# Optimization experiments

Hardware: AMD Instinct MI355X
Metric: run time of the kernel (lower is better)

The kernel has to match this reference:

```python
import jax, jax.numpy as jnp
from jax import lax
import numpy as np


D_MODEL = 1024
BATCH = 8
SEQ = 4096
DEPTH = 2

NSA_HEADS = 8
NSA_GROUPS = 2
NSA_HPG = NSA_HEADS // NSA_GROUPS
NSA_DK = 64
CMP_LEN = 32
CMP_STRIDE = 16
CMP_HID = 256
SLC_BLOCK = 64
SLC_TOPN = 16
WINDOW = 512
Q_BLOCK = 128
SGU_CHUNK = 128
SGU_GROUPS = 4
SGU_WIDTH = 512
SGU_GROUP_DIM = SGU_WIDTH // SGU_GROUPS
RWKV_HEADS = 8
RWKV_HEAD_DIM = 64
RWKV_WIDTH = RWKV_HEADS * RWKV_HEAD_DIM
DECAY_LORA = 64
AAA_LORA = 64
MV_LORA = 32
GATE_LORA = 128
N_BRANCH = 3
BRANCH_WIDTH = 512
D_FF = 2816
MACARON_WEIGHT = 0.5
RMS_EPS = 1e-6
LN_EPS = 1e-5
LNX_EPS = 64e-5
NEG_INF = -1e30
FORCE_SCORE = 1e4

NSA_SPLITS = (NSA_HEADS * NSA_DK,) + (NSA_GROUPS * NSA_DK,) * 6 + (3 * NSA_HEADS,)
RWKV_SPLITS = (RWKV_WIDTH,) * 3 + (DECAY_LORA, AAA_LORA, GATE_LORA)
RWKV_COLS = sum(RWKV_SPLITS)
IN_SPLITS = (sum(NSA_SPLITS), 2 * SGU_WIDTH, RWKV_COLS, N_BRANCH * D_MODEL)
IN_COLS = sum(IN_SPLITS)


def _split(z, sizes):
    return jnp.split(z, np.cumsum(sizes)[:-1].tolist(), axis=-1)


def rms_norm(x, g):
    xf = x.astype(jnp.float32)
    y = xf * lax.rsqrt(jnp.mean(jnp.square(xf), -1, keepdims=True) + RMS_EPS)
    return (y * g).astype(x.dtype)


def layer_norm(x, g, b):
    xf = x.astype(jnp.float32)
    mu = xf.mean(-1, keepdims=True)
    var = jnp.mean(jnp.square(xf - mu), -1, keepdims=True)
    return ((xf - mu) * lax.rsqrt(var + LN_EPS) * g + b).astype(x.dtype)


def _pre(x, g, m):
    return rms_norm(x, g) * (1 + m[:, 1][:, None]) + m[:, 0][:, None]


def _swiglu(h, w_in, w_out):
    w_gate, w_up = w_in[:, :D_FF], w_in[:, D_FF:]
    return (jax.nn.silu(h @ w_gate) * (h @ w_up)) @ w_out


def _alibi_slopes():
    h = np.arange(1, NSA_HEADS + 1, dtype=np.float32)
    return jnp.asarray(2.0 ** (-8.0 * h / NSA_HEADS), jnp.float32).reshape(NSA_GROUPS, NSA_HPG)


def _masked_softmax(s, valid):
    s = jnp.where(valid, s, NEG_INF)
    return jnp.where(valid, jax.nn.softmax(s, axis=-1), 0.0)


def _selection_map(n_cmp, n_slc):
    rs, rc = SLC_BLOCK // CMP_STRIDE, CMP_LEN // CMP_STRIDE
    j = np.arange(n_slc)[:, None, None]
    i = np.broadcast_to(rs * j - np.arange(rs)[None, :, None] - np.arange(rc)[None, None, :], (n_slc, rs, rc))
    jj = np.broadcast_to(j, i.shape)
    ok = (i >= 0) & (i < n_cmp)
    m = np.zeros((n_cmp, n_slc), np.float32)
    np.add.at(m, (i[ok], jj[ok]), 1.0)
    return jnp.asarray(m)


def _compress(blk, pe, w1, w2):
    B, n, L, G, DK = blk.shape
    blk = (blk + pe[:, None, :]).transpose(0, 1, 3, 2, 4).reshape(B, n, G, L * DK)
    return jax.nn.silu(blk @ w1) @ w2


def nsa_mixer(p, k_w1, k_w2, k_pe, v_w1, v_w2, v_pe):
    B, S, _ = p.shape
    G, HPG, DK = NSA_GROUPS, NSA_HPG, NSA_DK
    f32 = jnp.float32
    q, kc, vc, ks, vs, kw, vw, gt = _split(p, NSA_SPLITS)
    q = (q * NSA_DK ** -0.5).reshape(B, S, G, HPG, DK)
    kc, vc, ks, vs, kw, vw = [z.reshape(B, S, G, DK) for z in (kc, vc, ks, vs, kw, vw)]
    gt = jax.nn.sigmoid(gt.astype(f32)).reshape(B, S, G, HPG, 3)
    n_cmp = (S - CMP_LEN) // CMP_STRIDE + 1
    cmp_idx = np.arange(n_cmp)[:, None] * CMP_STRIDE + np.arange(CMP_LEN)[None, :]
    kc = _compress(kc[:, cmp_idx], k_pe, k_w1, k_w2)
    vc = _compress(vc[:, cmp_idx], v_pe, v_w1, v_w2)
    cmp_end = jnp.asarray(cmp_idx[:, -1], jnp.int32)
    n_slc = S // SLC_BLOCK
    n_top = min(SLC_TOPN, n_slc)
    sel_map = _selection_map(n_cmp, n_slc)
    ks = ks.reshape(B, n_slc, SLC_BLOCK, G, DK).transpose(0, 3, 1, 2, 4)
    vs = vs.reshape(B, n_slc, SLC_BLOCK, G, DK).transpose(0, 3, 1, 2, 4)
    pad = ((0, 0), (WINDOW, 0), (0, 0), (0, 0))
    kw, vw = jnp.pad(kw, pad), jnp.pad(vw, pad)
    slopes = _alibi_slopes()
    b_ix = jnp.arange(B)[:, None, None, None]
    g_ix = jnp.arange(G)[None, :, None, None]
    slc_ids = jnp.arange(n_slc, dtype=jnp.int32)
    n_qb = S // Q_BLOCK

    def to_blocks(z):
        return jnp.moveaxis(z.reshape((B, n_qb, Q_BLOCK) + z.shape[2:]), 1, 0)

    def one_block(args):
        qb, gb, s0 = args
        t = s0 + jnp.arange(Q_BLOCK, dtype=jnp.int32)
        d_c = (t[:, None] - cmp_end[None, :]).astype(f32)
        s_c = jnp.einsum('bqghd,bngd->bghqn', qb, kc, preferred_element_type=f32)
        p_c = _masked_softmax(s_c - slopes[:, :, None, None] * d_c, d_c >= 0)
        o_c = jnp.einsum('bghqn,bngd->bqghd', p_c.astype(vc.dtype), vc, preferred_element_type=f32)
        imp = jnp.einsum('bghqn,nj->bgqj', p_c, sel_map)
        cur = (t // SLC_BLOCK)[:, None]
        forced = (slc_ids == 0) | (slc_ids == cur) | (slc_ids == cur - 1)
        live = slc_ids * SLC_BLOCK <= t[:, None]
        imp = jnp.where(forced, FORCE_SCORE, jnp.where(live, imp, NEG_INF))
        _, sel = lax.top_k(imp, n_top)
        k_sel = ks[b_ix, g_ix, sel].reshape(B, G, Q_BLOCK, n_top * SLC_BLOCK, DK)
        v_sel = vs[b_ix, g_ix, sel].reshape(B, G, Q_BLOCK, n_top * SLC_BLOCK, DK)
        pos_s = (sel[..., None] * SLC_BLOCK + jnp.arange(SLC_BLOCK, dtype=jnp.int32)).reshape(B, G, Q_BLOCK, n_top * SLC_BLOCK)
        d_s = (t[:, None] - pos_s).astype(f32)[:, :, None]
        s_s = jnp.einsum('bqghd,bgqkd->bghqk', qb, k_sel, preferred_element_type=f32)
        p_s = _masked_softmax(s_s - slopes[:, :, None, None] * d_s, d_s >= 0)
        o_s = jnp.einsum('bghqk,bgqkd->bqghd', p_s.astype(v_sel.dtype), v_sel, preferred_element_type=f32)
        k_win = lax.dynamic_slice_in_dim(kw, s0, WINDOW + Q_BLOCK, axis=1)
        v_win = lax.dynamic_slice_in_dim(vw, s0, WINDOW + Q_BLOCK, axis=1)
        pos_w = s0 - WINDOW + jnp.arange(WINDOW + Q_BLOCK, dtype=jnp.int32)
        d_w = t[:, None] - pos_w[None, :]
        valid_w = (d_w >= 0) & (d_w < WINDOW) & (pos_w[None, :] >= 0)
        s_w = jnp.einsum('bqghd,bkgd->bghqk', qb, k_win, preferred_element_type=f32)
        p_w = _masked_softmax(s_w - slopes[:, :, None, None] * d_w.astype(f32), valid_w)
        o_w = jnp.einsum('bghqk,bkgd->bqghd', p_w.astype(v_win.dtype), v_win, preferred_element_type=f32)
        o = gb[..., 0:1] * o_c + gb[..., 1:2] * o_s + gb[..., 2:3] * o_w
        return o.reshape(B, Q_BLOCK, NSA_HEADS * NSA_DK).astype(p.dtype)

    starts = jnp.arange(n_qb, dtype=jnp.int32) * Q_BLOCK
    out = lax.map(one_block, (to_blocks(q), to_blocks(gt), starts))
    return jnp.moveaxis(out, 0, 1).reshape(B, S, NSA_HEADS * NSA_DK)


def sgu_mixer(p, ln_g, ln_b, w_s, b_s):
    B, S, _ = p.shape
    u, v = jnp.split(jax.nn.gelu(p), 2, axis=-1)
    v = layer_norm(v, ln_g, ln_b)
    v = v.reshape(B, S // SGU_CHUNK, SGU_CHUNK, SGU_GROUPS, SGU_GROUP_DIM)
    causal = jnp.tril(jnp.ones((SGU_CHUNK, SGU_CHUNK), dtype=bool))
    w = jnp.where(causal, w_s, 0).astype(v.dtype)
    s = jnp.einsum('gts,bnsgc->bntgc', w, v) + b_s.T[:, :, None]
    return u * s.reshape(B, S, SGU_WIDTH)


def rwkv7_mixer(p, mu, w0, w2, a0, a2, g2, k_k, k_a, r_k, lnx_g, lnx_b, v_first, v_res):
    B, S, _ = p.shape
    H, N = RWKV_HEADS, RWKV_HEAD_DIM
    f32 = jnp.float32
    p_prev = jnp.pad(p, ((0, 0), (1, 0), (0, 0)))[:, :-1]
    p = p + (p_prev - p) * mu
    r, k, v, wd, ad, gd = _split(p, RWKV_SPLITS)
    w = -jax.nn.softplus(-(w0 + jnp.tanh(wd) @ w2)) - 0.5
    a = jax.nn.sigmoid(a0 + ad @ a2)
    g = jax.nn.sigmoid(gd) @ g2
    if v_res is None:
        v_first = v
    else:
        v0, v1, v2 = v_res
        v = v + (v_first - v) * jax.nn.sigmoid(v0 + (v @ v1) @ v2)

    def heads(z):
        return z.astype(f32).reshape(B, S, H, N)

    kk = heads(k * k_k)
    kk = kk / jnp.maximum(jnp.linalg.norm(kk, axis=-1, keepdims=True), 1e-12)
    k = k * (1 + (a - 1) * k_a)
    rh, kh, vh, ah = heads(r), heads(k), heads(v), heads(a)
    decay = jnp.exp(-jnp.exp(heads(w)))
    xs = tuple(jnp.moveaxis(z, 1, 0) for z in (rh, decay, kh, vh, -kk, kk * ah))

    def step(state, inp):
        r_t, w_t, k_t, v_t, a_t, b_t = inp
        sa = jnp.einsum('bhij,bhj->bhi', state, a_t)
        state = state * w_t[:, :, None, :] + sa[..., None] * b_t[:, :, None, :] + v_t[..., None] * k_t[:, :, None, :]
        return state, jnp.einsum('bhij,bhj->bhi', state, r_t)

    _, y = lax.scan(step, jnp.zeros((B, H, N, N), f32), xs)
    y = jnp.moveaxis(y, 0, 1)
    mean = y.mean(-1, keepdims=True)
    var = jnp.mean(jnp.square(y - mean), -1, keepdims=True)
    y = ((y - mean) * lax.rsqrt(var + LNX_EPS)).reshape(B, S, RWKV_WIDTH) * lnx_g + lnx_b
    bonus = (jnp.sum(rh * kh * r_k, -1, keepdims=True) * vh).reshape(B, S, RWKV_WIDTH)
    y = (y + bonus) * g
    return y.astype(p.dtype), v_first


def setup_inputs(seed: int = 0) -> dict:
    key = jax.random.key(seed)
    ks = iter(jax.random.split(key, 40))
    L, D = DEPTH, D_MODEL

    def nrm(shape, s):
        return s * jax.random.normal(next(ks), shape, jnp.float32)

    return {
        'x': nrm((BATCH, SEQ, D), 1.0),
        'c': nrm((BATCH, D), 1.0),
        'ada_w': nrm((L, D, 9 * D), 0.5 * D ** -0.5),
        'ada_b': nrm((L, 9 * D), 0.02),
        'pre_g': 1.0 + nrm((L, 3, D), 0.1),
        'post_g': 1.0 + nrm((L, 3, D), 0.1),
        'ffn_w_in': nrm((L, 2, D, 2 * D_FF), D ** -0.5),
# ... rest of the reference not shown
```

## Files before the change

### kernel.hip

```cpp
#include <hip/hip_runtime.h>
#include <hip/hip_cooperative_groups.h>
#include <cstdio>
#include <cstdint>
namespace cg = cooperative_groups;

#ifndef COOP
#define COOP 1
#endif

typedef unsigned short u16;
using bf16x8 = __attribute__((ext_vector_type(8))) short;
using f32x4 = __attribute__((ext_vector_type(4))) float;

constexpr int T = 32768, D = 1024, SEQ = 4096, DFF = 2816;
constexpr int PS1 = 2072, PS2 = 3328;
constexpr int MIXC = 7192, MIXN = 4120;
constexpr size_t OFF_P1 = 0;
constexpr size_t OFF_P2 = OFF_P1 + (size_t)T * PS1 * 2;
constexpr size_t OFF_H = OFF_P2 + (size_t)T * PS2 * 2;
constexpr size_t OFF_WMIX = OFF_H + (size_t)T * 1024 * 2;
constexpr size_t OFF_WG = OFF_WMIX + (size_t)4224 * 1024 * 2;
constexpr size_t OFF_WB = OFF_WG + (size_t)3072 * 1024 * 2;
constexpr size_t OFF_WO = OFF_WB + (size_t)3 * 1024 * 512 * 2;
constexpr size_t OFF_W1 = OFF_WO + (size_t)1024 * 1024 * 2;
constexpr size_t OFF_WIN = OFF_W1 + (size_t)2 * 256 * 2048 * 2;
constexpr size_t OFF_WOUT = OFF_WIN + (size_t)5632 * 1024 * 2;
constexpr size_t OFF_VFIRST = OFF_WOUT + (size_t)1024 * 2816 * 2;
constexpr size_t OFF_VT = OFF_VFIRST + (size_t)T * 512 * 2;
constexpr size_t OFF_MOD = OFF_VT + (size_t)2 * 8 * 2 * 64 * 4096 * 2;
constexpr size_t OFF_PB = OFF_MOD + (size_t)2 * 8 * 9216 * 4;
constexpr size_t OFF_HID = OFF_PB + (size_t)1024 * 1792 * 2;
constexpr size_t OFF_KC = OFF_HID + (size_t)2 * 4096 * 256 * 2;
constexpr size_t OFF_VC = OFF_KC + (size_t)8 * 2 * 256 * 64 * 2;
constexpr size_t OFF_LV = OFF_VC + (size_t)8 * 2 * 64 * 256 * 2;
constexpr size_t OFF_CNT = OFF_LV + (size_t)T * 32 * 4;
constexpr size_t OFF_WL = OFF_CNT + 4096;
constexpr int WL_W2 = 0, WL_A2 = 512 * 64, WL_G2 = 2 * 512 * 64, WL_V1 = WL_G2 + 512 * 128, WL_V2 = WL_V1 + 64 * 512, WL_END = WL_V2 + 512 * 64;
constexpr size_t WS_END = OFF_WL + (size_t)WL_END * 2;
constexpr size_t OFF_ACT = OFF_P1;
constexpr size_t OFF_YF = OFF_ACT + (size_t)T * DFF * 2;
constexpr size_t OFF_H2 = OFF_P2;
constexpr size_t OFF_MERGED = OFF_P2;
constexpr size_t OFF_YM = OFF_MERGED + (size_t)T * 1024 * 2;
constexpr size_t OFF_YC = OFF_H;

constexpr int SMEM_BYTES = 73728;

struct Params { const float* in[35]; float* out; char* ws; };

__device__ __forceinline__ int tidx() { int t = __builtin_amdgcn_workitem_id_x(); asm volatile("" : "+v"(t)); return t; }
__device__ __forceinline__ void gbar(unsigned* cnt, unsigned target) {
  asm volatile("s_waitcnt vmcnt(0) lgkmcnt(0)" ::: "memory");
  __syncthreads();
  if (tidx() == 0) {
    __builtin_amdgcn_fence(__ATOMIC_RELEASE, "agent");
    asm volatile("s_waitcnt vmcnt(0)" ::: "memory");
    __hip_atomic_fetch_add(cnt, 1u, __ATOMIC_RELAXED, __HIP_MEMORY_SCOPE_AGENT);
    while (__hip_atomic_load(cnt, __ATOMIC_RELAXED, __HIP_MEMORY_SCOPE_AGENT) < target) __builtin_amdgcn_s_sleep(1);
    __builtin_amdgcn_fence(__ATOMIC_ACQUIRE, "agent");
    asm volatile("s_waitcnt vmcnt(0)" ::: "memory");
  }
  __syncthreads();
}
__device__ __forceinline__ float dpp_sum16(float v) {
  v += __int_as_float(__builtin_amdgcn_update_dpp(0, __float_as_int(v), 0xB1, 0xF, 0xF, true));
  v += __int_as_float(__builtin_amdgcn_update_dpp(0, __float_as_int(v), 0x4E, 0xF, 0xF, true));
  v += __int_as_float(__builtin_amdgcn_update_dpp(0, __float_as_int(v), 0x141, 0xF, 0xF, true));
  v += __int_as_float(__builtin_amdgcn_update_dpp(0, __float_as_int(v), 0x140, 0xF, 0xF, true));
  return v;
}
__device__ __forceinline__ float bf2f(u16 u) { return __uint_as_float(((unsigned)u) << 16); }
__device__ __forceinline__ u16 f2bf(float f) { __bf16 r = (__bf16)f; return *(u16*)&r; }
typedef __attribute__((ext_vector_type(2))) float f2_t;
typedef __attribute__((ext_vector_type(2))) __bf16 b2_t;
__device__ __forceinline__ unsigned pack2(float a, float b) { f2_t v = {a, b}; b2_t r = __builtin_convertvector(v, b2_t); return *(unsigned*)&r; }
__device__ __forceinline__ float sigmoidf_(float x) { return 1.f / (1.f + __expf(-x)); }
__device__ __forceinline__ float siluf_(float x) { return x / (1.f + __expf(-x)); }
__device__ __forceinline__ float geluf_(float x) { float u = 0.7978845608028654f * (x + 0.044715f * x * x * x); return x / (1.f + __expf(-2.f * u)); }
__device__ __forceinline__ float tanhf_(float x) { return 1.f - 2.f / (1.f + __expf(2.f * x)); }
__device__ __forceinline__ float wave_sum(float v) {
#pragma unroll
  for (int o = 32; o >= 1; o >>= 1) v += __shfl_xor(v, o);
  return v;
}
__device__ __forceinline__ f32x4 mfma16(bf16x8 a, bf16x8 b, f32x4 c) { return __builtin_amdgcn_mfma_f32_16x16x32_bf16(a, b, c, 0, 0, 0); }

__device__ __forceinline__ void conv_w(const float* src, int ld, int K, u16* dst, int NR, int nvalid, int coff, int kind, char* smem, int kvalid = 1 << 30) {
  float* tl = (float*)smem;
  const int tid = tidx();
  const int ktn = K >> 6, ntile = (NR >> 6) * ktn;
  for (int tix = blockIdx.x; tix < ntile; tix += gridDim.x) {
    const int R0 = (tix / ktn) << 6, k0 = (tix % ktn) << 6;
    const int c = tid & 63, kq = tid >> 6;
    const int R = R0 + c;
    int sc; bool ok;
    if (kind == 0) { sc = coff + R; ok = R < nvalid; }
    else { int ntl = R >> 7, w = (R >> 6) & 1, n = (R >> 4) & 3, r = R & 15; sc = ((n >= 2) ? DFF : 0) + ntl * 64 + w * 32 + (n & 1) * 16 + r; ok = true; }
#pragma unroll 4
    for (int i = 0; i < 16; ++i) {
      int k = k0 + kq * 16 + i;
      tl[c * 65 + kq * 16 + i] = (ok && k < kvalid) ? src[(size_t)k * ld + sc] : 0.f;
    }
    __syncthreads();
    {
      const int r = tid >> 2, ks = tid & 3;
      const float* s = tl + r * 65 + ks * 16;
      uint4 o0, o1;
      o0.x = pack2(s[0], s[1]); o0.y = pack2(s[2], s[3]); o0.z = pack2(s[4], s[5]); o0.w = pack2(s[6], s[7]);
      o1.x = pack2(s[8], s[9]); o1.y = pack2(s[10], s[11]); o1.z = pack2(s[12], s[13]); o1.w = pack2(s[14], s[15]);
      uint4* dp = (uint4*)(dst + (size_t)(R0 + r) * K + k0 + ks * 16);
      dp[0] = o0; dp[1] = o1;
    }
    __syncthreads();
  }
}

__device__ __forceinline__ void conv_ffn(const Params& p, int l, int f, char* smem) {
  conv_w(p.in[6] + (size_t)(l * 2 + f) * D * (2 * DFF), 2 * DFF, D, (u16*)(p.ws + OFF_WIN), 5632, 5632, 0, 1, smem);
  conv_w(p.in[7] + (size_t)(l * 2 + f) * DFF * D, D, DFF, (u16*)(p.ws + OFF_WOUT), 1024, 1024, 0, 0, smem);
}
__device__ __forceinline__ void conv_mix(const Params& p, int l, char* smem) {
  const float* mw = p.in[8] + (size_t)l * D * MIXC;
  conv_w(mw, MIXC, D, (u16*)(p.ws + OFF_WMIX), 4224, MIXN, 0, 0, smem);
  conv_w(mw, MIXC, D, (u16*)(p.ws + OFF_WG), 3072, 3072, MIXN, 0, smem);
  for (int i = 0; i < 3; ++i)
    conv_w(p.in[9] + (size_t)(l * 3 + i) * 512 * D, D, 512, (u16*)(p.ws + OFF_WB) + (size_t)i * 1024 * 512, 1024, 1024, 0, 0, smem);
  conv_w(p.in[10] + (size_t)l * D * D, D, D, (u16*)(p.ws + OFF_WO), 1024, 1024, 0, 0, smem);
  conv_w(p.in[11] + (size_t)l * 2048 * 256, 256, 2048, (u16*)(p.ws + OFF_W1), 256, 256, 0, 0, smem);
  conv_w(p.in[14] + (size_t)l * 2048 * 256, 256, 2048, (u16*)(p.ws + OFF_W1) + (size_t)256 * 2048, 256, 256, 0, 0, smem);
  u16* WL = (u16*)(p.ws + OFF_WL);
  conv_w(p.in[23] + (size_t)l * 64 * 512, 512, 64, WL + WL_W2, 512, 512, 0, 0, smem);
  conv_w(p.in[25] + (size_t)l * 64 * 512, 512, 64, WL + WL_A2, 512, 512, 0, 0, smem);
  conv_w(p.in[26] + (size_t)l * 128 * 512, 512, 128, WL + WL_G2, 512, 512, 0, 0, smem);
  if (l > 0) {
    conv_w(p.in[33], 32, 512, WL + WL_V1, 64, 32, 0, 0, smem);
    conv_w(p.in[34], 512, 64, WL + WL_V2, 512, 512, 0, 0, smem, 32);
  }
}

__device__ __forceinline__ void phase_mod(const Params& p, char* smem) {
  float* cond = (float*)smem;
  float* red = cond + 8192;
  const int tid = tidx();
  float* MOD = (float*)(p.ws + OFF_MOD);
  for (int item = blockIdx.x; item < 288; item += gridDim.x) {
    for (int e = tid; e < 8192; e += 256) cond[e] = siluf_(p.in[1][e]);
    __syncthreads();
    const int l = item / 144, n0 = (item % 144) * 64, col = n0 + (tid & 63), kq = tid >> 6;
    float acc[8];
#pragma unroll
    for (int b = 0; b < 8; ++b) acc[b] = 0.f;
    const float* w = p.in[2] + (size_t)l * D * 9216 + col;
#pragma unroll 4
    for (int k = kq * 256; k < kq * 256 + 256; ++k) {
      float wv = w[(size_t)k * 9216];
#pragma unroll
      for (int b = 0; b < 8; ++b) acc[b] += cond[b * 1024 + k] * wv;
    }
#pragma unroll
    for (int b = 0; b < 8; ++b) red[(kq * 8 + b) * 64 + (tid & 63)] = acc[b];
    __syncthreads();
    for (int e = tid; e < 512; e += 256) {
      int b = e >> 6, c = e & 63;
      float s = red[(0 * 8 + b) * 64 + c] + red[(1 * 8 + b) * 64 + c] + red[(2 * 8 + b) * 64 + c] + red[(3 * 8 + b) * 64 + c];
      MOD[(size_t)(l * 8 + b) * 9216 + n0 + c] = s + p.in[3][(size_t)l * 9216 + n0 + c];
    }
    __syncthreads();
  }
}

__device__ __forceinline__ void phase_norm(const float* xin, float* xout, const u16* y, const float* postg, const float* gate, float wgt,
                           const float* preg, const float* shift, const float* scale, u16* h) {
  const int lane = tidx() & 63, wid = tidx() >> 6;
  for (int row = blockIdx.x * 4 + wid; row < T; row += gridDim.x * 4) {
    const int b = row >> 12;
    float4 xv[4];
#pragma unroll
    for (int i = 0; i < 4; ++i) xv[i] = *(const float4*)(xin + (size_t)row * D + i * 256 + lane * 4);
    if (y) {
      float yv[4][4]; float ss = 0.f;
#pragma unroll
      for (int i = 0; i < 4; ++i) {
        uint2 u = *(const uint2*)(y + (size_t)row * D + i * 256 + lane * 4);
        yv[i][0] = bf2f((u16)(u.x & 0xffff)); yv[i][1] = bf2f((u16)(u.x >> 16));
        yv[i][2] = bf2f((u16)(u.y & 0xffff)); yv[i][3] = bf2f((u16)(u.y >> 16));
        ss += yv[i][0] * yv[i][0] + yv[i][1] * yv[i][1] + yv[i][2] * yv[i][2] + yv[i][3] * yv[i][3];
      }
      ss = wave_sum(ss);
      const float rs = rsqrtf(ss * (1.f / 1024.f) + 1e-6f) * wgt;
#pragma unroll
      for (int i = 0; i < 4; ++i) {
        const int c = i * 256 + lane * 4;
        float4 g = *(const float4*)(gate + (size_t)b * 9216 + c);
        float4 pg = *(const float4*)(postg + c);
        xv[i].x += g.x * yv[i][0] * rs * pg.x; xv[i].y += g.y * yv[i][1] * rs * pg.y;
        xv[i].z += g.z * yv[i][2] * rs * pg.z; xv[i].w += g.w * yv[i][3] * rs * pg.w;
      }
    }
    if (xout) {
#pragma unroll
      for (int i = 0; i < 4; ++i) *(float4*)(xout + (size_t)row * D + i * 256 + lane * 4) = xv[i];
    }
    if (h) {
      float ss = 0.f;
#pragma unroll
      for (int i = 0; i < 4; ++i) ss += xv[i].x * xv[i].x + xv[i].y * xv[i].y + xv[i].z * xv[i].z + xv[i].w * xv[i].w;
      ss = wave_sum(ss);
      const float rs = rsqrtf(ss * (1.f / 1024.f) + 1e-6f);
#pragma unroll
      for (int i = 0; i < 4; ++i) {
        const int c = i * 256 + lane * 4;
        float4 pg = *(const float4*)(preg + c);
        float4 sh = *(const float4*)(shift + (size_t)b * 9216 + c);
        float4 sc = *(const float4*)(scale + (size_t)b * 9216 + c);
        uint2 o;
        o.x = pack2(xv[i].x * rs * pg.x * (1.f + sc.x) + sh.x, xv[i].y * rs * pg.y * (1.f + sc.y) + sh.y);
        o.y = pack2(xv[i].z * rs * pg.z * (1.f + sc.z) + sh.z, xv[i].w * rs * pg.w * (1.f + sc.w) + sh.w);
        *(uint2*)(h + (size_t)row * D + c) = o;
      }
    }
  }
}

template <int NS, class FA, class FB>
__device__ __forceinline__ void gemm_loop(f32x4 (&acc)[4][NS], const FA& fa, const FB& fb, int K, u16* sm) {
  constexpr int BN = 32 * NS;
  constexpr int NBV = BN / 32;
  const int tid = tidx(), lane = tid & 63, wid = tid >> 6, wr = wid >> 1, wc = wid & 1, fr = lane & 15, fq = lane >> 4;
  u16* As = sm; u16* Bs = sm + 2 * 128 * 64;
  uint4 ra0[4], rb0[NBV], ra1[4], rb1[NBV];
  const int nt = K >> 6;
  const int lrow = tid >> 3, lk = (tid & 7) * 8;
  const int lsw = lrow * 64 + (((tid & 7) ^ ((lrow >> 1) & 7)) << 3);
  const int c0 = (fq ^ ((fr >> 1) & 7)) << 3, c1 = c0 ^ 32;
#define G_LOAD(RA, RB, KT) { const int kb_ = (KT) << 6; \
    _Pragma("unroll") for (int i = 0; i < 4; ++i) RA[i] = fa(lrow + 32 * i, kb_ + lk); \
    _Pragma("unroll") for (int i = 0; i < NBV; ++i) RB[i] = fb(lrow + 32 * i, kb_ + lk); }
#define G_STORE(RA, RB, BUF) { u16* Aw_ = As + (BUF) * 128 * 64 + lsw; u16* Bw_ = Bs + (BUF) * BN * 64 + lsw; \
    _Pragma("unroll") for (int i = 0; i < 4; ++i) *(uint4*)(Aw_ + i * 32 * 64) = RA[i]; \
    _Pragma("unroll") for (int i = 0; i < NBV; ++i) *(uint4*)(Bw_ + i * 32 * 64) = RB[i]; }
#define G_COMPUTE(BUF) { const u16* Ab = As + (BUF) * 128 * 64 + (wr * 64 + fr) * 64; \
    const u16* Bb = Bs + (BUF) * BN * 64 + (wc * 16 * NS + fr) * 64; \
    _Pragma("unroll") for (int ks = 0; ks < 2; ++ks) { bf16x8 a[4], b[NS]; const int co = ks ? c1 : c0; \
      _Pragma("unroll") for (int m = 0; m < 4; ++m) a[m] = *(const bf16x8*)(Ab + m * 16 * 64 + co); \
      _Pragma("unroll") for (int n = 0; n < NS; ++n) b[n] = *(const bf16x8*)(Bb + n * 16 * 64 + co); \
      __builtin_amdgcn_s_setprio(1); \
      _Pragma("unroll") for (int m = 0; m < 4; ++m) _Pragma("unroll") for (int n = 0; n < NS; ++n) acc[m][n] = mfma16(a[m], b[n], acc[m][n]); \
      __builtin_amdgcn_s_setprio(0); } }
  G_LOAD(ra0, rb0, 0)
  if (nt > 1) G_LOAD(ra1, rb1, 1)
  G_STORE(ra0, rb0, 0)
  __syncthreads();
#pragma unroll 1
  for (int kt = 0; kt < nt; kt += 2) {
    if (kt + 2 < nt) G_LOAD(ra0, rb0, kt + 2)
    G_COMPUTE(0)
    if (kt + 1 < nt) G_STORE(ra1, rb1, 1)
    __syncthreads();
    if (kt + 1 >= nt) break;
    if (kt + 3 < nt) G_LOAD(ra1, rb1, kt + 3)
    G_COMPUTE(1)
    if (kt + 2 < nt) G_STORE(ra0, rb0, 0)
    __syncthreads();
  }
#undef G_LOAD
#undef G_STORE
#undef G_COMPUTE
}

template <int NS>
__device__ __forceinline__ void gemm_loop_dma(f32x4 (&acc)[4][NS], const u16* Ab, int lda, const u16* Bb, int ldb, int K, u16* sm) {
  constexpr int BN = 32 * NS;
  constexpr int NBV = BN / 32;
  const int tid = tidx(), lane = tid & 63, wid = tid >> 6, wr = wid >> 1, wc = wid & 1, fr = lane & 15, fq = lane >> 4;
  u16* As = sm; u16* Bs = sm + 2 * 128 * 64;
  const int nt = K >> 6;
  const int lrow = tid >> 3;
  const int gk = (((tid & 7) ^ ((lrow >> 1) & 7)) << 3);
  const int c0 = (fq ^ ((fr >> 1) & 7)) << 3, c1 = c0 ^ 32;
  const u16* ga = Ab + (size_t)lrow * lda + gk;
  const u16* gb = Bb + (size_t)lrow * ldb + gk;
#define D_ISSUE(KT, BUF) { const int kb_ = (KT) << 6; \
    _Pragma("unroll") for (int i = 0; i < 4; ++i) \
      __builtin_amdgcn_global_load_lds((const unsigned*)(ga + (size_t)(32 * i) * lda + kb_), (unsigned*)(As + (BUF) * 128 * 64 + (tid + 256 * i) * 8), 16, 0, 0); \
    _Pragma("unroll") for (int i = 0; i < NBV; ++i) \
      __builtin_amdgcn_global_load_lds((const unsigned*)(gb + (size_t)(32 * i) * ldb + kb_), (unsigned*)(Bs + (BUF) * BN * 64 + (tid + 256 * i) * 8), 16, 0, 0); }
#define D_COMPUTE(BUF) { const u16* Ap = As + (BUF) * 128 * 64 + (wr * 64 + fr) * 64; \
    const u16* Bp = Bs + (BUF) * BN * 64 + (wc * 16 * NS + fr) * 64; \
    _Pragma("unroll") for (int ks = 0; ks < 2; ++ks) { bf16x8 a[4], b[NS]; const int co = ks ? c1 : c0; \
      _Pragma("unroll") for (int m = 0; m < 4; ++m) a[m] = *(const bf16x8*)(Ap + m * 16 * 64 + co); \
      _Pragma("unroll") for (int n = 0; n < NS; ++n) b[n] = *(const bf16x8*)(Bp + n * 16 * 64 + co); \
      __builtin_amdgcn_s_setprio(1); \
      _Pragma("unroll") for (int m = 0; m < 4; ++m) _Pragma("unroll") for (int n = 0; n < NS; ++n) acc[m][n] = mfma16(a[m], b[n], acc[m][n]); \
      __builtin_amdgcn_s_setprio(0); } }
  D_ISSUE(0, 0)
#pragma unroll 1
  for (int kt = 0; kt < nt; kt += 2) {
    __syncthreads();
    if (kt + 1 < nt) D_ISSUE(kt + 1, 1)
    D_COMPUTE(0)
    if (kt + 1 >= nt) break;
    __syncthreads();
    if (kt + 2 < nt) D_ISSUE(kt + 2, 0)
    D_COMPUTE(1)
  }
  __syncthreads();
#undef D_ISSUE
#undef D_COMPUTE
}

__device__ __forceinline__ bool tile_map(int it, int NT, int& mt, int& nt) {
  const int g = gridDim.x;
  if ((g & 7) == 0) {
    const int xcd = blockIdx.x & 7, bx = blockIdx.x >> 3, nbx = g >> 3;
    const int lid = bx + it * nbx;
    if (lid >= 32 * NT) return false;
    const int grp = lid / (8 * NT), rem = lid - grp * 8 * NT;
    nt = rem >> 3; mt = xcd * 32 + grp * 8 + (rem & 7);
    return true;
  } else {
    const int id = blockIdx.x + it * g;
    if (id >= 256 * NT) return false;
    nt = id % NT; mt = id / NT;
    return true;
  }
}

#define ZERO_ACC(acc, NSV) _Pragma("unroll") for (int m_ = 0; m_ < 4; ++m_) _Pragma("unroll") for (int n_ = 0; n_ < NSV; ++n_) acc[m_][n_] = f32x4{0.f, 0.f, 0.f, 0.f};

__device__ __forceinline__ void phase_ffn_in(const Params& p, char* smem) {
  const u16* H = (const u16*)(p.ws + OFF_H); const u16* W = (const u16*)(p.ws + OFF_WIN); u16* ACT = (u16*)(p.ws + OFF_ACT);
  const int lane = tidx() & 63, wid = tidx() >> 6, wr = wid >> 1, wc = wid & 1, fr = lane & 15, fq = lane >> 4;
  int mt, nt;
  for (int it = 0; tile_map(it, 44, mt, nt); ++it) {
    const int m0 = mt * 128, n0 = nt * 128;
    f32x4 acc[4][4]; ZERO_ACC(acc, 4)
    gemm_loop_dma<4>(acc, H + (size_t)m0 * 1024, 1024, W + (size_t)n0 * 1024, 1024, 1024, (u16*)smem);
#pragma unroll
    for (int m = 0; m < 4; ++m)
#pragma unroll
      for (int n = 0; n < 2; ++n) {
        const int col = nt * 64 + wc * 32 + n * 16 + fr;
        const int r0 = m0 + wr * 64 + m * 16 + fq * 4;
#pragma unroll
        for (int j = 0; j < 4; ++j) ACT[(size_t)(r0 + j) * DFF + col] = f2bf(siluf_(acc[m][n][j]) * acc[m][n + 2][j]);
      }
  }
}

__device__ __forceinline__ void phase_gemm_plain(const u16* A, int lda, const u16* Bt, int K, u16* C, char* smem) {
  const int lane = tidx() & 63, wid = tidx() >> 6, wr = wid >> 1, wc = wid & 1, fr = lane & 15, fq = lane >> 4;
  int mt, nt;
  for (int it = 0; tile_map(it, 8, mt, nt); ++it) {
    const int m0 = mt * 128, n0 = nt * 128;
    f32x4 acc[4][4]; ZERO_ACC(acc, 4)
    gemm_loop_dma<4>(acc, A + (size_t)m0 * lda, lda, Bt + (size_t)n0 * K, K, K, (u16*)smem);
#pragma unroll
    for (int m = 0; m < 4; ++m)
#pragma unroll
      for (int n = 0; n < 4; ++n) {
        const int col = n0 + wc * 64 + n * 16 + fr;
        const int r0 = m0 + wr * 64 + m * 16 + fq * 4;
#pragma unroll
// ... 703 lines not shown
#define MINIT (-1e20f)
template <int MODE, bool FULL>
__device__ __forceinline__ void attn_scores(f32x4 (&st)[4][2], const u16* kbase, int kstride, int key0, const bf16x8 (&qf)[2][2],
                                            const float (&slope)[2], int t, bool selbit, int c16, int q4) {
  const float fb = (float)(key0 + q4 * 4 - t);
#pragma unroll
  for (int mk = 0; mk < 4; ++mk) {
    const u16* kp = kbase + (size_t)(mk * 16 + c16) * kstride + q4 * 8;
    const bf16x8 k0 = *(const bf16x8*)kp, k1 = *(const bf16x8*)(kp + 32);
#pragma unroll
    for (int nq = 0; nq < 2; ++nq) {
      f32x4 a = {0.f, 0.f, 0.f, 0.f};
      a = mfma16(k0, qf[nq][0], a);
      a = mfma16(k1, qf[nq][1], a);
      if (FULL) {
        const float c0 = slope[nq] * fb;
#pragma unroll
        for (int j = 0; j < 4; ++j) {
          const float v = a[j] + (c0 + slope[nq] * (float)(mk * 16 + j));
          a[j] = (MODE == 1) ? (selbit ? v : NEGV) : v;
        }
      } else {
#pragma unroll
        for (int j = 0; j < 4; ++j) {
          const int key = key0 + mk * 16 + q4 * 4 + j;
          int dist; bool valid;
          if (MODE == 0) { dist = t - (16 * key + 31); valid = dist >= 0; }
          else if (MODE == 1) { dist = t - key; valid = (dist >= 0) && selbit; }
          else { dist = t - key; valid = (dist >= 0) && (dist < 512); }
          a[j] = valid ? (a[j] - slope[nq] * (float)dist) : NEGV;
        }
      }
      st[mk][nq] = a;
    }
  }
}

template <int MODE, bool FULL>
__device__ __forceinline__ void attn_tile(AttnState& S, const u16* kbase, int kstride, const u16* vtbase, int vstride, int key0,
                                          const bf16x8 (&qf)[2][2], const float (&slope)[2], int t, bool selbit, int c16, int q4) {
  f32x4 st[4][2];
  attn_scores<MODE, FULL>(st, kbase, kstride, key0, qf, slope, t, selbit, c16, q4);
  __builtin_amdgcn_sched_barrier(0);
#pragma unroll
  for (int nq = 0; nq < 2; ++nq) {
    float mx = fmaxf(fmaxf(st[0][nq][0], st[0][nq][1]), fmaxf(st[0][nq][2], st[0][nq][3]));
#pragma unroll
    for (int mk = 1; mk < 4; ++mk) mx = fmaxf(mx, fmaxf(fmaxf(st[mk][nq][0], st[mk][nq][1]), fmaxf(st[mk][nq][2], st[mk][nq][3])));
    mx = fmaxf(mx, __shfl_xor(mx, 16)); mx = fmaxf(mx, __shfl_xor(mx, 32));
    const float mnew = fmaxf(S.m[nq], mx);
    const float alpha = __builtin_amdgcn_exp2f(S.m[nq] - mnew);
    S.m[nq] = mnew;
    float ls = S.ls[nq] * alpha;
#pragma unroll
    for (int md = 0; md < 4; ++md) { S.ot[md][nq][0] *= alpha; S.ot[md][nq][1] *= alpha; S.ot[md][nq][2] *= alpha; S.ot[md][nq][3] *= alpha; }
#pragma unroll
    for (int mk = 0; mk < 4; ++mk)
#pragma unroll
      for (int j = 0; j < 4; ++j) {
        const float pv = __builtin_amdgcn_exp2f(st[mk][nq][j] - mnew);
        st[mk][nq][j] = pv; ls += pv;
      }
    S.ls[nq] = ls;
  }
#pragma unroll
  for (int s2 = 0; s2 < 2; ++s2) {
    __builtin_amdgcn_sched_barrier(0);
    bf16x8 pb[2];
#pragma unroll
    for (int nq = 0; nq < 2; ++nq) {
      uint4 u;
      u.x = pack2(st[2 * s2][nq][0], st[2 * s2][nq][1]); u.y = pack2(st[2 * s2][nq][2], st[2 * s2][nq][3]);
      u.z = pack2(st[2 * s2 + 1][nq][0], st[2 * s2 + 1][nq][1]); u.w = pack2(st[2 * s2 + 1][nq][2], st[2 * s2 + 1][nq][3]);
      pb[nq] = *(bf16x8*)&u;
    }
#pragma unroll
    for (int md = 0; md < 4; ++md) {
      const bf16x8 vf = *(const bf16x8*)(vtbase + (size_t)(md * 16 + c16) * vstride + s2 * 32 + q4 * 8);
#pragma unroll
      for (int nq = 0; nq < 2; ++nq) S.ot[md][nq] = mfma16(vf, pb[nq], S.ot[md][nq]);
    }
  }
}

__device__ __forceinline__ void attn_reset(AttnState& S) {
#pragma unroll
  for (int nq = 0; nq < 2; ++nq) { S.m[nq] = MINIT; S.ls[nq] = 0.f;
#pragma unroll
    for (int md = 0; md < 4; ++md) S.ot[md][nq] = f32x4{0.f, 0.f, 0.f, 0.f}; }
}
__device__ __forceinline__ void attn_fold(AttnState& S, float* oacc, const u16* gp, int br, float (&invl)[2], int lane) {
#pragma unroll
  for (int nq = 0; nq < 2; ++nq) {
    float l = S.ls[nq];
    l += __shfl_xor(l, 16); l += __shfl_xor(l, 32);
    const float inv = (l > 0.f) ? 1.f / l : 0.f;
    invl[nq] = inv;
    const float f = bf2f(gp[nq * 6 + br]) * inv;
#pragma unroll
    for (int md = 0; md < 4; ++md)
#pragma unroll
      for (int j = 0; j < 4; ++j) {
        float* a = oacc + ((md * 2 + nq) * 4 + j) * 64 + lane;
        const float v = f * S.ot[md][nq][j];
        if (br == 0) *a = v; else *a += v;
      }
  }
}

__device__ __forceinline__ void phase_nsa(const Params& p, char* smem, unsigned* queue) {
  u16* P1 = (u16*)(p.ws + OFF_P1);
  const u16* KC = (const u16*)(p.ws + OFF_KC); const u16* VC = (const u16*)(p.ws + OFF_VC); const u16* VT = (const u16*)(p.ws + OFF_VT);
  const int tid = tidx(), lane = tid & 63, wid = tid >> 6;
  const int c16 = lane & 15, q4 = lane >> 4, tq = lane & 7;
  float* ps = (float*)smem + wid * 2048;
  float* oacc = (float*)(smem + 32768) + wid * 2048;
  int* qslot = (int*)(smem + 65536);
#pragma unroll 1
  for (;;) {
    if (tid == 0) *qslot = (int)atomicAdd(queue, 1u);
    __syncthreads();
    const int it = *qslot;
    if (it >= 2048) break;
    const int bg = it & 15;
    const int tqd = 127 - (it >> 4);
    const int b = bg >> 1, g = bg & 1;
    const int t0 = (tqd * 4 + wid) * 8;
    const int tok0 = b * 4096 + t0;
    const int t = t0 + tq;
    const int cur = t0 >> 6;
#pragma unroll
    for (int i = 0; i < 8; ++i) *(float4*)(ps + i * 256 + lane * 4) = float4{0.f, 0.f, 0.f, 0.f};
    bf16x8 qf[2][2]; float slope[2];
    const u16* gp = P1 + (size_t)(tok0 + tq) * PS1 + 1024 + (g * 4 + (c16 >> 3)) * 3;
#pragma unroll
    for (int nq = 0; nq < 2; ++nq) {
      const int hh = nq * 2 + (c16 >> 3);
      const u16* rp = P1 + (size_t)(tok0 + tq) * PS1;
      qf[nq][0] = *(const bf16x8*)(rp + (g * 4 + hh) * 64 + q4 * 8);
      qf[nq][1] = *(const bf16x8*)(rp + (g * 4 + hh) * 64 + 32 + q4 * 8);
      slope[nq] = exp2f(-(float)(g * 4 + hh + 1)) * 1.4426950408889634f;
    }
    AttnState S;
    float invl[2];
    const u16* kcb = KC + (size_t)(b * 2 + g) * 256 * 64;
    const u16* vcb = VC + (size_t)(b * 2 + g) * 64 * 256;
    int ntc = 0;
    if (t0 + 7 >= 31) ntc = (((t0 + 7 - 31) >> 4) >> 6) + 1;
    attn_reset(S);
#pragma unroll 1
    for (int kt = 0; kt < ntc; ++kt) attn_tile<0, false>(S, kcb + (size_t)kt * 64 * 64, 64, vcb + kt * 64, 256, kt * 64, qf, slope, t, true, c16, q4);
    attn_fold(S, oacc, gp, 0, invl, lane);
#pragma unroll 1
    for (int kt = 0; kt < ntc; ++kt) {
      f32x4 st[4][2];
      attn_scores<0, false>(st, kcb + (size_t)kt * 64 * 64, 64, kt * 64, qf, slope, t, true, c16, q4);
#pragma unroll
      for (int mk = 0; mk < 4; ++mk) {
        f32x4 hs;
#pragma unroll
        for (int j = 0; j < 4; ++j) {
          const float a0 = st[mk][0][j], a1 = st[mk][1][j];
          const float p0 = __builtin_amdgcn_exp2f(a0 - S.m[0]) * invl[0];
          const float p1 = __builtin_amdgcn_exp2f(a1 - S.m[1]) * invl[1];
          float v = p0 + p1;
          v += __shfl_xor(v, 8);
          hs[j] = v;
        }
        if (c16 < 8) *(f32x4*)(ps + c16 * 256 + kt * 64 + mk * 16 + q4 * 4) = hs;
      }
    }
    __syncthreads();
    unsigned long long selm = 0ull, un = 0ull;
#pragma unroll 1
    for (int tqq = 0; tqq < 8; ++tqq) {
      const float* pr = ps + tqq * 256;
      float imp = pr[4 * lane];
      if (lane > 0) imp += pr[4 * lane - 4] + 2.f * (pr[4 * lane - 3] + pr[4 * lane - 2] + pr[4 * lane - 1]);
      const bool forced = (lane == 0) || (lane == cur) || (lane == cur - 1);
      const bool live = lane <= cur;
      const float val = forced ? 1e4f : (live ? imp : NEGV);
      int rank = 0;
#pragma unroll 8
      for (int i = 0; i < 64; ++i) {
        const float vi = __uint_as_float(__builtin_amdgcn_readlane(__float_as_uint(val), i));
        rank += ((vi > val) || (vi == val && i < lane)) ? 1 : 0;
      }
      const unsigned long long bal = __ballot((rank < 16) && live);
      if (tq == tqq) selm = bal;
      un |= bal;
    }
    __syncthreads();
    attn_reset(S);
    {
      const u16* vtb = VT + (size_t)((0 * 8 + b) * 2 + g) * 64 * 4096;
#pragma unroll 1
      for (int j = 0; j <= cur; ++j) {
        if (!((un >> j) & 1ull)) continue;
        const bool sb = (selm >> j) & 1ull;
        const u16* kb_ = P1 + (size_t)(b * 4096 + j * 64) * PS1 + 768 + g * 64;
        if (j < cur) attn_tile<1, true>(S, kb_, PS1, vtb + j * 64, 4096, j * 64, qf, slope, t, sb, c16, q4);
        else attn_tile<1, false>(S, kb_, PS1, vtb + j * 64, 4096, j * 64, qf, slope, t, sb, c16, q4);
      }
    }
    attn_fold(S, oacc, gp, 1, invl, lane);
    attn_reset(S);
    {
      const u16* vtb = VT + (size_t)((1 * 8 + b) * 2 + g) * 64 * 4096;
      int j0 = t0 - 511; if (j0 < 0) j0 = 0; j0 >>= 6;
#pragma unroll 1
      for (int j = j0; j <= cur; ++j) {
        const u16* kb_ = P1 + (size_t)(b * 4096 + j * 64) * PS1 + 896 + g * 64;
        const bool full = (j < cur) && (j * 64 >= t0 + 7 - 511);
        if (full) attn_tile<2, true>(S, kb_, PS1, vtb + j * 64, 4096, j * 64, qf, slope, t, true, c16, q4);
        else attn_tile<2, false>(S, kb_, PS1, vtb + j * 64, 4096, j * 64, qf, slope, t, true, c16, q4);
      }
    }
    attn_fold(S, oacc, gp, 2, invl, lane);
#pragma unroll
    for (int nq = 0; nq < 2; ++nq) {
      const int hh = nq * 2 + (c16 >> 3);
      u16* rp = P1 + (size_t)(tok0 + tq) * PS1 + (g * 4 + hh) * 64;
#pragma unroll
      for (int md = 0; md < 4; ++md) {
        const float* a = oacc + ((md * 2 + nq) * 4) * 64 + lane;
        uint2 o; o.x = pack2(a[0], a[64]); o.y = pack2(a[128], a[192]);
        *(uint2*)(rp + md * 16 + q4 * 4) = o;
      }
    }
  }
}

__device__ __forceinline__ const float* modp(const Params& p, int l, int sub, int kind) {
  return (const float*)(p.ws + OFF_MOD) + (size_t)l * 8 * 9216 + sub * 3072 + kind * 1024;
}

__device__ __forceinline__ void run_phase(const Params& p, int ph, char* smem) {
  char* ws = p.ws;
  if (ph == 0) {
    if (blockIdx.x == 0) { unsigned* c = (unsigned*)(ws + OFF_CNT); for (int e = tidx(); e < 1024; e += 256) c[e] = 0u; }
    phase_mod(p, smem);
  }
  int l = 0, s = -1;
  if (ph >= 2) { l = (ph - 2) / 14; s = (ph - 2) % 14; }
  const float* preg = p.in[4] + (size_t)l * 3 * 1024; const float* postg = p.in[5] + (size_t)l * 3 * 1024;
  const bool is_norm = (ph == 1) || s == 2 || s == 10 || s == 13;
  if (is_norm) {
    const float* xin = p.out; float* xout = p.out; const u16* y = nullptr; const float* pg = nullptr; const float* gate = nullptr; float wgt = 0.f;
    const float* prg = nullptr; const float* sh = nullptr; const float* sc = nullptr; u16* h = (u16*)(ws + OFF_H);
    if (ph == 1) { xin = p.in[0]; prg = p.in[4]; sh = modp(p, 0, 0, 0); sc = modp(p, 0, 0, 1); }
    else if (s == 2) { y = (const u16*)(ws + OFF_YF); pg = postg; gate = modp(p, l, 0, 2); wgt = 0.5f; prg = preg + 1024; sh = modp(p, l, 1, 0); sc = modp(p, l, 1, 1); }
    else if (s == 10) { y = (const u16*)(ws + OFF_YM); pg = postg + 1024; gate = modp(p, l, 1, 2); wgt = 1.0f; prg = preg + 2048; sh = modp(p, l, 2, 0); sc = modp(p, l, 2, 1); }
    else { y = (const u16*)(ws + OFF_YF); pg = postg + 2048; gate = modp(p, l, 2, 2); wgt = 0.5f;
      if (l == 0) { prg = p.in[4] + 3 * 1024; sh = modp(p, 1, 0, 0); sc = modp(p, 1, 0, 1); } else { h = nullptr; } }
    phase_norm(xin, xout, y, pg, gate, wgt, prg, sh, sc, h);
  }
  {
    int cl = -1, cf = 0;
    if (ph == 0) { cl = 0; cf = 0; } else if (s == 2) { cl = l; cf = 1; } else if (s == 13 && l == 0) { cl = 1; cf = 0; }
    if (cl >= 0) conv_ffn(p, cl, cf, smem);
    if (cl >= 0 && cf == 0) conv_mix(p, cl, smem);
  }
  if (s == 0 || s == 11) phase_ffn_in(p, smem);
  if (s == 1 || s == 12 || s == 9) {
    const bool o = (s == 9);
    phase_gemm_plain((const u16*)(ws + (o ? OFF_MERGED : OFF_ACT)), o ? 1024 : DFF, (const u16*)(ws + (o ? OFF_WO : OFF_WOUT)), o ? 1024 : DFF,
                     (u16*)(ws + (o ? OFF_YM : OFF_YF)), smem);
  }
  if (s == 3) phase_inproj(p, smem);
  if (s == 4) { phase_prep1(p, l); phase_sgu(p, l, smem); phase_cmp1(p, l, smem); }
  if (s == 5) { phase_prep2m(p, l, smem); phase_cmp2(p, l); }
  if (s == 6) {
    const int nb = gridDim.x;
    const int sid = (nb >= 512) ? (((int)blockIdx.x & 1) ? -1 : ((int)blockIdx.x >> 1)) : (int)blockIdx.x;
    const int sstride = (nb >= 512) ? (nb >> 1) : nb;
    if (sid >= 0) {
      __builtin_amdgcn_s_setprio(3);
      for (int it = sid; it < 256; it += sstride) scan_item(p, it, smem);
      __builtin_amdgcn_s_setprio(0);
    }
    phase_nsa(p, smem, (unsigned*)(ws + OFF_CNT) + 64 + l * 64);
  }
  if (s == 7) phase_postm(p, l, smem);
  if (s == 8) phase_merge(p, smem);
}

constexpr int NPHASE = 30;

#if COOP
typedef const float* __attribute__((address_space(4))) const* kargp_t;
template <int PH>
__device__ __forceinline__ void run_seq(char* smem, cg::grid_group& grid) {
  if constexpr (PH < NPHASE) {
    {
      kargp_t ka = (kargp_t)__builtin_amdgcn_kernarg_segment_ptr();
      asm volatile("" : "+s"(ka));
      Params q;
#pragma unroll
      for (int i = 0; i < 35; ++i) q.in[i] = ka[i];
      q.out = (float*)ka[35];
      q.ws = (char*)ka[36];
      run_phase(q, PH, smem);
    }
    if constexpr (PH == 0) grid.sync();
    else if constexpr (PH + 1 < NPHASE) {
      kargp_t kb = (kargp_t)__builtin_amdgcn_kernarg_segment_ptr();
      asm volatile("" : "+s"(kb));
      gbar((unsigned*)((char*)kb[36] + OFF_CNT), (unsigned)PH * gridDim.x);
    }
    run_seq<PH + 1>(smem, grid);
  }
}

__global__ void __launch_bounds__(256, 2) mega(Params p) {
  __shared__ __attribute__((aligned(16))) char smem[SMEM_BYTES];
  cg::grid_group grid = cg::this_grid();
  run_seq<0>(smem, grid);
}
#endif

template <int PH>
__global__ void __launch_bounds__(256, 2) kph(Params p) {
  __shared__ __attribute__((aligned(16))) char smem[SMEM_BYTES];
  run_phase(p, PH, smem);
}

template <int PH>
static void launch_seq(const Params& p, int grid, hipStream_t stream) {
  if constexpr (PH < NPHASE) {
    kph<PH><<<grid, 256, 0, stream>>>(p);
    launch_seq<PH + 1>(p, grid, stream);
  }
}

extern "C" void kernel_launch(void* const* d_in, const int* in_sizes, int n_in, void* d_out, int out_size, void* d_ws, size_t ws_size,
                              hipStream_t stream) {
  static int grid_blocks = 0;
  if (!grid_blocks) {
    int dev = 0, cus = 0, per_cu = 0;
    hipGetDevice(&dev);
    hipDeviceGetAttribute(&cus, hipDeviceAttributeMultiprocessorCount, dev);
    #if COOP
    hipOccupancyMaxActiveBlocksPerMultiprocessor(&per_cu, mega, 256, 0);
#else
    per_cu = 2;
#endif
    if (per_cu > 2) per_cu = 2;
    if (per_cu < 1) per_cu = 1;
    grid_blocks = cus * per_cu;
  }
  Params p{};
  for (int i = 0; i < 35; ++i) p.in[i] = (const float*)d_in[i];
  p.out = (float*)d_out;
  p.ws = (char*)d_ws;
#if COOP
  void* args[] = {&p};
  hipError_t e = hipLaunchCooperativeKernel((void*)mega, dim3(grid_blocks), dim3(256), args, 0, stream);
  if (e != hipSuccess) fprintf(stderr, "cooperative launch failed: %s (grid %d)\n", hipGetErrorString(e), grid_blocks);
#else
  launch_seq<0>(p, grid_blocks, stream);
#endif
}
```

Measured before the change: 9.350 ms.

## Replace flat grid barrier with hierarchical per-XCD two-level barrier

Swaps the single global atomic counter barrier between phases for a two-level barrier. Blocks first arrive on a per-XCD counter, and only the last arriver of each XCD touches a top-level counter before releasing its XCD through a generation flag. This cuts contention on one cross-die atomic across all blocks. It adds a setup step after phase 0 that counts blocks per XCD, plus a memset of the barrier area before each launch, and it relies on the XCC_ID hardware register for block placement.

```diff
diff --git a/kernel.hip b/kernel.hip
--- a/kernel.hip
+++ b/kernel.hip
@@ -36,7 +36,9 @@
 constexpr size_t OFF_CNT = OFF_LV + (size_t)T * 32 * 4;
 constexpr size_t OFF_WL = OFF_CNT + 4096;
 constexpr int WL_W2 = 0, WL_A2 = 512 * 64, WL_G2 = 2 * 512 * 64, WL_V1 = WL_G2 + 512 * 128, WL_V2 = WL_V1 + 64 * 512, WL_END = WL_V2 + 512 * 64;
-constexpr size_t WS_END = OFF_WL + (size_t)WL_END * 2;
+constexpr size_t OFF_XB = (OFF_WL + (size_t)WL_END * 2 + 255) & ~(size_t)255;
+constexpr size_t XB_BYTES = 32768;
+constexpr size_t WS_END = OFF_XB + XB_BYTES;
 constexpr size_t OFF_ACT = OFF_P1;
 constexpr size_t OFF_YF = OFF_ACT + (size_t)T * DFF * 2;
 constexpr size_t OFF_H2 = OFF_P2;
@@ -59,6 +61,41 @@
     while (__hip_atomic_load(cnt, __ATOMIC_RELAXED, __HIP_MEMORY_SCOPE_AGENT) < target) __builtin_amdgcn_s_sleep(1);
     __builtin_amdgcn_fence(__ATOMIC_ACQUIRE, "agent");
     asm volatile("s_waitcnt vmcnt(0)" ::: "memory");
+  }
+  __syncthreads();
+}
+#define XB_XCNT(j) (256 + 64 * (j))
+#define XB_XSUB(j) (1280 + 64 * (j))
+#define XB_XGEN(j) (2304 + 64 * (j))
+#define XB_TOP 3328
+#define XB_TOPGEN 3392
+#define XB_SLOT(b) (4096 + 2 * (b))
+__device__ __forceinline__ unsigned xb_ld(unsigned* p) { return __hip_atomic_load(p, __ATOMIC_RELAXED, __HIP_MEMORY_SCOPE_AGENT); }
+__device__ __forceinline__ unsigned xb_add(unsigned* p, unsigned v) { return __hip_atomic_fetch_add(p, v, __ATOMIC_RELAXED, __HIP_MEMORY_SCOPE_AGENT); }
+__device__ __forceinline__ unsigned xb_xcc_id() { return (unsigned)__builtin_amdgcn_s_getreg((3 << 11) | 20) & 0xFu; }
+__device__ __forceinline__ void gbar_xcd(unsigned* bar) {
+  asm volatile("s_waitcnt vmcnt(0) lgkmcnt(0)" ::: "memory");
+  __syncthreads();
+  if (tidx() == 0) {
+    const unsigned x = xb_xcc_id();
+    const unsigned nloc = xb_ld(&bar[XB_SLOT(blockIdx.x)]), nx = xb_ld(&bar[XB_SLOT(blockIdx.x) + 1]);
+    const unsigned old = xb_add(&bar[XB_XSUB(x)], 1u);
+    const unsigned gen = old / nloc;
+    if (old + 1u == (gen + 1u) * nloc) {
+      __builtin_amdgcn_fence(__ATOMIC_RELEASE, "agent");
+      asm volatile("s_waitcnt vmcnt(0)" ::: "memory");
+      const unsigned og = xb_add(&bar[XB_TOP], 1u);
+      const unsigned tg = og / nx;
+      if (og + 1u == (tg + 1u) * nx) xb_add(&bar[XB_TOPGEN], 1u);
+      else while (xb_ld(&bar[XB_TOPGEN]) == tg) __builtin_amdgcn_s_sleep(1);
+      __builtin_amdgcn_fence(__ATOMIC_ACQUIRE, "agent");
+      xb_add(&bar[XB_XGEN(x)], 1u);
+      asm volatile("s_waitcnt vmcnt(0)" ::: "memory");
+    } else {
+      while (xb_ld(&bar[XB_XGEN(x)]) == gen) __builtin_amdgcn_s_sleep(1);
+      __builtin_amdgcn_fence(__ATOMIC_ACQUIRE, "agent");
+      asm volatile("s_waitcnt vmcnt(0)" ::: "memory");
+    }
   }
   __syncthreads();
 }
@@ -1368,11 +1405,22 @@
       q.ws = (char*)ka[36];
       run_phase(q, PH, smem);
     }
-    if constexpr (PH == 0) grid.sync();
-    else if constexpr (PH + 1 < NPHASE) {
+    if constexpr (PH == 0) {
       kargp_t kb = (kargp_t)__builtin_amdgcn_kernarg_segment_ptr();
       asm volatile("" : "+s"(kb));
-      gbar((unsigned*)((char*)kb[36] + OFF_CNT), (unsigned)PH * gridDim.x);
+      unsigned* bar = (unsigned*)((char*)kb[36] + OFF_XB);
+      if (tidx() == 0) xb_add(&bar[XB_XCNT(xb_xcc_id())], 1u);
+      grid.sync();
+      if (tidx() == 0) {
+        const unsigned x = xb_xcc_id();
+        unsigned nloc = 1u, nx = 0u;
+        for (unsigned j = 0; j < 16; ++j) { const unsigned c = xb_ld(&bar[XB_XCNT(j)]); nx += (c > 0u) ? 1u : 0u; if (j == x) nloc = c; }
+        __hip_atomic_store(&bar[XB_SLOT(blockIdx.x)], nloc, __ATOMIC_RELAXED, __HIP_MEMORY_SCOPE_AGENT); __hip_atomic_store(&bar[XB_SLOT(blockIdx.x) + 1], nx, __ATOMIC_RELAXED, __HIP_MEMORY_SCOPE_AGENT);
+      }
+    } else if constexpr (PH + 1 < NPHASE) {
+      kargp_t kb = (kargp_t)__builtin_amdgcn_kernarg_segment_ptr();
+      asm volatile("" : "+s"(kb));
+      gbar_xcd((unsigned*)((char*)kb[36] + OFF_XB));
     }
     run_seq<PH + 1>(smem, grid);
   }
@@ -1420,6 +1468,7 @@
   p.out = (float*)d_out;
   p.ws = (char*)d_ws;
 #if COOP
+  hipMemsetAsync((char*)d_ws + OFF_XB, 0, XB_BYTES, stream);
   void* args[] = {&p};
   hipError_t e = hipLaunchCooperativeKernel((void*)mega, dim3(grid_blocks), dim3(256), args, 0, stream);
   if (e != hipSuccess) fprintf(stderr, "cooperative launch failed: %s (grid %d)\n", hipGetErrorString(e), grid_blocks);
```

Result: faster. 8.230 ms (-12.0%).
